# Kernel tuning notes

Measured on AMD Instinct MI355X. Metric: run time of the kernel, lower is better.

Reference implementation:

```python
"""Two-layer chunk-causal hybrid encoder trunk (post-norm, DeepNorm residual scaling).

Each layer:
  mixers run in parallel on the normalised stream x (B,S,D):
    A forgetting attention (FoX), B Griffin recurrent block (conv + RG-LRU, GeLU gate),
    C stick-breaking attention, D chunked band attention with learned clipped relative bias.
  One combined input projection feeds all four mixers. Each branch output is projected to
  D_MODEL and scaled by a per-channel sigmoid gate computed from x. The gated sum goes
  through one output projection.
  x <- LN(alpha*x + mixer(x));  x <- LN(alpha*x + W2 relu(W1 x)^2)
Input x: (BATCH, SEQ, D_MODEL) float32. Output: (BATCH, SEQ, D_MODEL).
"""
import jax, jax.numpy as jnp
from jax import lax

D_MODEL = 2048
BATCH = 1
SEQ = 8192
DEPTH = 2

CHUNK = 64
Q_BLOCK = 128
HEAD_DIM = 128
N_BRANCH = 4
BRANCH_WIDTH = D_MODEL // N_BRANCH
N_HEADS = BRANCH_WIDTH // HEAD_DIM
LRU_WIDTH = BRANCH_WIDTH
LRU_BLOCKS = N_HEADS
LRU_BLOCK = LRU_WIDTH // LRU_BLOCKS
CONV_WIDTH = 4
LRU_C = 8.0
LOOKBACK_CHUNKS = 8
BAND_CHUNKS = LOOKBACK_CHUNKS + 1
REL_CLIP = 256
REL_TABLE = REL_CLIP + CHUNK
D_FF = 4 * D_MODEL
ALPHA = (2.0 * DEPTH) ** 0.25
BETA = (8.0 * DEPTH) ** -0.25
LN_EPS = 1e-5

IN_SIZES = (
    BRANCH_WIDTH, BRANCH_WIDTH, BRANCH_WIDTH, N_HEADS,
    LRU_WIDTH, LRU_WIDTH,
    BRANCH_WIDTH, BRANCH_WIDTH, BRANCH_WIDTH,
    BRANCH_WIDTH, BRANCH_WIDTH, BRANCH_WIDTH,
)
D_IN = sum(IN_SIZES)


F32 = jnp.float32


def layer_norm(x, g, b):
    xf = x.astype(F32)
    mu = jnp.mean(xf, axis=-1, keepdims=True)
    var = jnp.mean(jnp.square(xf - mu), axis=-1, keepdims=True)
    y = (xf - mu) * lax.rsqrt(var + LN_EPS) * g.astype(F32) + b.astype(F32)
    return y.astype(x.dtype)


def split_cols(u, sizes):
    outs, off = [], 0
    for n in sizes:
        outs.append(u[..., off:off + n])
        off += n
    return outs


def heads(t):
    b, s, _ = t.shape
    return t.reshape(b, s, N_HEADS, HEAD_DIM)


def fox_attention(q, k, v, f_logit):
    """Forgetting attention. q,k,v: (B,S,H,Dh); f_logit: (B,S,H). Frame-causal (s <= t)."""
    B, S, H, Dh = q.shape
    nb = S // Q_BLOCK
    cum_f = jnp.cumsum(jax.nn.log_sigmoid(f_logit.astype(F32)), axis=1)
    cum_f_k = cum_f.transpose(0, 2, 1)
    qb = q.reshape(B, nb, Q_BLOCK, H, Dh).transpose(1, 0, 2, 3, 4)
    fb = cum_f.reshape(B, nb, Q_BLOCK, H).transpose(1, 0, 3, 2)
    kpos = jnp.arange(S)
    scale = Dh ** -0.5

    def block(args):
        i, qi, fi = args
        s = jnp.einsum('bqhd,bkhd->bhqk', qi, k).astype(F32) * scale
        s = s + fi[..., :, None] - cum_f_k[:, :, None, :]
        qpos = i * Q_BLOCK + jnp.arange(Q_BLOCK)
        s = jnp.where(kpos[None, :] <= qpos[:, None], s, -jnp.inf)
        p = jax.nn.softmax(s, axis=-1)
        return jnp.einsum('bhqk,bkhd->bqhd', p.astype(v.dtype), v)

    out = lax.map(block, (jnp.arange(nb), qb, fb))
    return out.transpose(1, 0, 2, 3, 4).reshape(B, S, H * Dh)


def stick_breaking_attention(q, k, v):
    """Stick-breaking attention, strictly causal (s < t). q,k,v: (B,S,H,Dh)."""
    B, S, H, Dh = q.shape
    nb = S // Q_BLOCK
    qb = q.reshape(B, nb, Q_BLOCK, H, Dh).transpose(1, 0, 2, 3, 4)
    kpos = jnp.arange(S)
    scale = Dh ** -0.5

    def block(args):
        i, qi = args
        z = jnp.einsum('bqhd,bkhd->bhqk', qi, k).astype(F32) * scale
        qpos = i * Q_BLOCK + jnp.arange(Q_BLOCK)
        mask = kpos[None, :] < qpos[:, None]
        log_1m_beta = jnp.where(mask, jax.nn.log_sigmoid(-z), 0.0)
        later = lax.cumsum(log_1m_beta, axis=3, reverse=True) - log_1m_beta
        a = jnp.where(mask, jnp.exp(jax.nn.log_sigmoid(z) + later), 0.0)
        return jnp.einsum('bhqk,bkhd->bqhd', a.astype(v.dtype), v)

    out = lax.map(block, (jnp.arange(nb), qb))
    return out.transpose(1, 0, 2, 3, 4).reshape(B, S, H * Dh)


def chunk_band_attention(q, k, v, rel_bias):
    """Each frame attends to its own chunk and the previous LOOKBACK_CHUNKS chunks.
    q,k,v: (B,S,H,Dh); rel_bias: (H, REL_TABLE) indexed by clipped distance t - s."""
    B, S, H, Dh = q.shape
    nc = S // CHUNK
    qc = q.reshape(B, nc, CHUNK, H, Dh)
    pad = ((0, 0), (LOOKBACK_CHUNKS, 0), (0, 0), (0, 0), (0, 0))
    kc = jnp.pad(k.reshape(B, nc, CHUNK, H, Dh), pad)
    vc = jnp.pad(v.reshape(B, nc, CHUNK, H, Dh), pad)
    kband = jnp.concatenate([kc[:, j:j + nc] for j in range(BAND_CHUNKS)], axis=2)
    vband = jnp.concatenate([vc[:, j:j + nc] for j in range(BAND_CHUNKS)], axis=2)
    kidx = jnp.arange(BAND_CHUNKS * CHUNK)
    dist = LOOKBACK_CHUNKS * CHUNK + jnp.arange(CHUNK)[:, None] - kidx[None, :]
    ridx = jnp.clip(dist, -(CHUNK - 1), REL_CLIP) + (CHUNK - 1)
    bias = rel_bias.astype(F32)[:, ridx]
    chunk_of_slot = jnp.arange(nc)[:, None] - LOOKBACK_CHUNKS + jnp.arange(BAND_CHUNKS)[None, :]
    valid = jnp.repeat(chunk_of_slot >= 0, CHUNK, axis=1)
    s = jnp.einsum('bcqhd,bckhd->bchqk', qc, kband).astype(F32) * (Dh ** -0.5)
    s = s + bias[None, None]
    s = jnp.where(valid[None, :, None, None, :], s, -jnp.inf)
    p = jax.nn.softmax(s, axis=-1)
    out = jnp.einsum('bchqk,bckhd->bcqhd', p.astype(v.dtype), vband)
    return out.reshape(B, S, H * Dh)


def recurrent_branch(xr, yr, conv_w, conv_b, w_r, b_r, w_i, b_i, lam):
    """Griffin recurrent block: causal depthwise conv -> RG-LRU, times GeLU gate. (B,S,W)."""
    B, S, W = xr.shape
    xp = jnp.pad(xr, ((0, 0), (CONV_WIDTH - 1, 0), (0, 0)))
    xc = conv_b
    for j in range(CONV_WIDTH):
        xc = xc + xp[:, j:j + S] * conv_w[j]
    xg = xc.reshape(B, S, LRU_BLOCKS, LRU_BLOCK)
    r = jax.nn.sigmoid(jnp.einsum('bsnc,ncd->bsnd', xg, w_r).reshape(B, S, W) + b_r)
    gi = jax.nn.sigmoid(jnp.einsum('bsnc,ncd->bsnd', xg, w_i).reshape(B, S, W) + b_i)
    log_a = LRU_C * r.astype(F32) * jax.nn.log_sigmoid(lam.astype(F32))
    a = jnp.exp(log_a)
    inp = jnp.sqrt(-jnp.expm1(2.0 * log_a)) * (gi * xc).astype(F32)

    def combine(left, right):
        a1, b1 = left
        a2, b2 = right
        return a1 * a2, a2 * b1 + b2

    _, h = lax.associative_scan(combine, (a, inp), axis=1)
    return h.astype(xr.dtype) * jax.nn.gelu(yr)


def setup_inputs(seed: int = 0) -> dict:
    key = jax.random.key(seed)
    ks = jax.random.split(key, 24)
    L, D, Wb = DEPTH, D_MODEL, BRANCH_WIDTH

    def nrm(k, shape, scale):
        return jax.random.normal(k, shape, F32) * scale

    u = jax.random.uniform(ks[9], (L, LRU_WIDTH), F32, 0.9, 0.999)
    a0 = u ** (1.0 / LRU_C)
    lru_lambda = jnp.log(a0) - jnp.log1p(-a0)
    return {
        "x": nrm(ks[0], (BATCH, SEQ, D), 1.0),
        "ln_in_g": 1.0 + nrm(ks[1], (D,), 0.02),
        "ln_in_b": nrm(ks[2], (D,), 0.02),
        "w_in": nrm(ks[3], (L, D, D_IN), D ** -0.5),
        "b_forget": 3.0 + nrm(ks[4], (L, N_HEADS), 0.5),
        "conv_w": nrm(ks[5], (L, CONV_WIDTH, LRU_WIDTH), CONV_WIDTH ** -0.5),
        "conv_b": nrm(ks[6], (L, LRU_WIDTH), 0.02),
        "w_r": nrm(ks[7], (L, LRU_BLOCKS, LRU_BLOCK, LRU_BLOCK), LRU_BLOCK ** -0.5),
        "b_r": nrm(ks[8], (L, LRU_WIDTH), 0.02),
        "w_i": nrm(ks[10], (L, LRU_BLOCKS, LRU_BLOCK, LRU_BLOCK), LRU_BLOCK ** -0.5),
        "b_i": nrm(ks[11], (L, LRU_WIDTH), 0.02),
        "lru_lambda": lru_lambda,
        "rel_bias": nrm(ks[12], (L, N_HEADS, REL_TABLE), 0.1),
        "w_branch": nrm(ks[13], (L, N_BRANCH, Wb, D), Wb ** -0.5),
        "w_gate": nrm(ks[14], (L, N_BRANCH, D, D), D ** -0.5),
        "b_gate": nrm(ks[15], (L, N_BRANCH, D), 0.02),
        "w_out": nrm(ks[16], (L, D, D), BETA * D ** -0.5),
        "ln1_g": 1.0 + nrm(ks[17], (L, D), 0.02),
        "ln1_b": nrm(ks[18], (L, D), 0.02),
        "w_ff1": nrm(ks[19], (L, D, D_FF), D ** -0.5),
        "w_ff2": nrm(ks[20], (L, D_FF, D), BETA * D_FF ** -0.5),
        "ln2_g": 1.0 + nrm(ks[21], (L, D), 0.02),
        "ln2_b": nrm(ks[22], (L, D), 0.02),
    }


def reference(x, ln_in_g, ln_in_b, w_in, b_forget, conv_w, conv_b, w_r, b_r, w_i, b_i,
              lru_lambda, rel_bias, w_branch, w_gate, b_gate, w_out, ln1_g, ln1_b,
              w_ff1, w_ff2, ln2_g, ln2_b):
    x = layer_norm(x, ln_in_g, ln_in_b)
    for l in range(DEPTH):
        u = x @ w_in[l]
        (fq, fk, fv, ff, rx, ry, sq, sk, sv, cq, ck, cv) = split_cols(u, IN_SIZES)
        o_fox = fox_attention(heads(fq), heads(fk), heads(fv), ff + b_forget[l])
        o_lru = recurrent_branch(rx, ry, conv_w[l], conv_b[l], w_r[l], b_r[l],
                                 w_i[l], b_i[l], lru_lambda[l])
        o_sb = stick_breaking_attention(heads(sq), heads(sk), heads(sv))
        o_ch = chunk_band_attention(heads(cq), heads(ck), heads(cv), rel_bias[l])
        merged = None
        for g, o in enumerate((o_fox, o_lru, o_sb, o_ch)):
            gate = jax.nn.sigmoid(x @ w_gate[l, g] + b_gate[l, g])
            term = gate * (o @ w_branch[l, g])
            merged = term if merged is None else merged + term
        x = layer_norm(ALPHA * x + merged @ w_out[l], ln1_g[l], ln1_b[l])
        hid = jnp.square(jax.nn.relu(x @ w_ff1[l]))
        x = layer_norm(ALPHA * x + hid @ w_ff2[l], ln2_g[l], ln2_b[l])
    return x
```

## Files before the change

kernel.hip:

```cpp
#include <hip/hip_runtime.h>
#include <hip/hip_cooperative_groups.h>
#include <cstdio>
#include <cstdint>
namespace cg = cooperative_groups;
__device__ __forceinline__ int tid_fresh() { int t = threadIdx.x; asm volatile("" : "+v"(t)); return t; }
namespace pg8 {
#define PG8_LAS __attribute__((address_space(3)))
typedef unsigned short bf16_t;
typedef short bf16x8 __attribute__((ext_vector_type(8)));
typedef float f32x4 __attribute__((ext_vector_type(4)));
typedef unsigned u32x4 __attribute__((ext_vector_type(4)));
constexpr int BM = 256, BK = 64, HALF = 128, HTB = HALF * BK * 2  , STAGE_BYTES = 8 * HTB, NXCD = 8, WGM = 8;

__host__ __device__ __forceinline__ int lds_byte(int r, int c) { const int st = (r >> 4) * 2 + (c >> 5), rr = r & 15, cc = c & 31, ob = rr * 64 + cc * 2; return st * 1024 + (ob ^ (((ob >> 9) & 1) << 5)); }
__host__ __device__ __forceinline__ void stage_rc(int b, int& R, int& C) { const int st = b / 1024, sb = b % 1024, swz = sb ^ (((sb >> 9) & 1) << 5); R = (st >> 1) * 16 + swz / 64; C = (st & 1) * 32 + (swz % 64) / 2; }
__host__ __device__ __forceinline__ int perm32(int rho) { const int n = rho >> 4, i = rho & 15; return 8 * (i >> 2) + 4 * n + (i & 3); }

struct Unit { int pm, pn; };
struct Gemm { const bf16_t* A; const bf16_t* Bt; int M, N, K; };

struct StaticOrder {
    int nM, nN, nwg, G, c;
    __host__ __device__ void init(int M, int N, int G_, int c_) { nM = M / BM; nN = N / BM; nwg = nM * nN; G = G_; c = c_; }
    __host__ __device__ bool next(int i, Unit& u) const {
        const long L = (long)i * G + c; if (L >= nwg) return false;
        int wgid = (int)L; { const int q = nwg / NXCD, r = nwg % NXCD, xcd = wgid % NXCD, off = wgid / NXCD; wgid = (xcd < r ? xcd * (q + 1) : r * (q + 1) + (xcd - r) * q) + off; }
        const int nig = WGM * nN, gid = wgid / nig, fm = gid * WGM, gsz = (nM - fm) < WGM ? (nM - fm) : WGM;
        u.pm = fm + ((wgid % nig) % gsz); u.pn = (wgid % nig) / gsz; return true;
    }
    __device__ __forceinline__ void a_ready(const Unit&) const {}
    __device__ __forceinline__ void done(const Unit&) const {}
};

__device__ __forceinline__ unsigned cvt_pk_bf16(float lo, float hi) { unsigned r; asm volatile("v_cvt_pk_bf16_f32 %0, %1, %2" : "=v"(r) : "v"(lo), "v"(hi)); return r; }
__device__ __forceinline__ unsigned pk_bf16(float lo, float hi) { typedef float f2 __attribute__((ext_vector_type(2))); typedef __bf16 b2 __attribute__((ext_vector_type(2))); f2 v = {lo, hi}; b2 b = __builtin_convertvector(v, b2); return __builtin_bit_cast(unsigned, b); }
__device__ __forceinline__ float sigmoidf_(float x) { return __builtin_amdgcn_rcpf(1.0f + __builtin_amdgcn_exp2f(-1.4426950408889634f * x)); }
constexpr int LDU_ = 5632, NG_ = 8192;
struct EpiIn {
    static constexpr bool PERM = true, AFTER_DRAIN = false;
    bf16_t* U; bf16_t* G; const float* bgate; unsigned* kc2max; float c2;
    __device__ __forceinline__ void operator()(const f32x4 (&acc)[2][2][4][2], const Unit& u, int wr, int wc, int fr, int fq) const {
        const int row0 = u.pm * BM + wr * 64 + fr;
        if (u.pn < 22) {
            const bool isq = (u.pn < 2) || (u.pn == 10) || (u.pn == 11) || (u.pn == 16) || (u.pn == 17);
            const float sc = isq ? c2 : 1.0f;
            const int col0 = u.pn * BM + wc * 32 + 8 * fq;
#pragma unroll
            for (int ai = 0; ai < 2; ++ai)
#pragma unroll
                for (int m = 0; m < 4; ++m) { bf16_t* rowp = U + (size_t)(row0 + ai * HALF + m * 16) * LDU_ + col0;
#pragma unroll
                    for (int bj = 0; bj < 2; ++bj) { const f32x4 v0 = acc[ai][bj][m][0] * sc, v1 = acc[ai][bj][m][1] * sc; u32x4 w;
                        w.x = pk_bf16(v0[0], v0[1]); w.y = pk_bf16(v0[2], v0[3]); w.z = pk_bf16(v1[0], v1[1]); w.w = pk_bf16(v1[2], v1[3]); *(u32x4*)(rowp + bj * HALF) = w; } }
            if (u.pn == 2 || u.pn == 3) {
#pragma unroll
                for (int bj = 0; bj < 2; ++bj) { float mx = 0.f;
#pragma unroll
                    for (int ai = 0; ai < 2; ++ai)
#pragma unroll
                        for (int m = 0; m < 4; ++m) { const f32x4 a = acc[ai][bj][m][0], b = acc[ai][bj][m][1];
                            float s = (a[0] * a[0] + a[1] * a[1]) + (a[2] * a[2] + a[3] * a[3]) + (b[0] * b[0] + b[1] * b[1]) + (b[2] * b[2] + b[3] * b[3]);
                            s += __shfl_xor(s, 16); s += __shfl_xor(s, 32); mx = fmaxf(mx, s); }
                    mx = fmaxf(mx, __shfl_xor(mx, 1)); mx = fmaxf(mx, __shfl_xor(mx, 2)); mx = fmaxf(mx, __shfl_xor(mx, 4)); mx = fmaxf(mx, __shfl_xor(mx, 8));
                    if (fr == 0 && fq == 0) atomicMax(kc2max + ((u.pn - 2) * 2 + bj) * 4 + wc, __float_as_uint(mx)); }
            }
        } else {
            const int gcol0 = (u.pn - 22) * BM + wc * 32 + 8 * fq;
#pragma unroll
            for (int bj = 0; bj < 2; ++bj) { const f32x4 b0 = *(const f32x4*)(bgate + gcol0 + bj * HALF), b1 = *(const f32x4*)(bgate + gcol0 + bj * HALF + 4);
#pragma unroll
                for (int ai = 0; ai < 2; ++ai)
#pragma unroll
                    for (int m = 0; m < 4; ++m) { const f32x4 v0 = acc[ai][bj][m][0] + b0, v1 = acc[ai][bj][m][1] + b1; u32x4 w;
                        w.x = pk_bf16(sigmoidf_(v0[0]), sigmoidf_(v0[1])); w.y = pk_bf16(sigmoidf_(v0[2]), sigmoidf_(v0[3]));
                        w.z = pk_bf16(sigmoidf_(v1[0]), sigmoidf_(v1[1])); w.w = pk_bf16(sigmoidf_(v1[2]), sigmoidf_(v1[3]));
                        *(u32x4*)(G + (size_t)(row0 + ai * HALF + m * 16) * NG_ + gcol0 + bj * HALF) = w; } }
        }
    }
};
struct EpiBranch {
    static constexpr bool PERM = true, AFTER_DRAIN = false;
    const bf16_t* G; float* MF; bf16_t* MB;
    __device__ __forceinline__ void operator()(const f32x4 (&acc)[2][2][4][2], const Unit& u, int wr, int wc, int fr, int fq) const {
        const int g = u.pm >> 5, pmr = u.pm & 31, pnr = u.pn & 7;
        const int row0 = pmr * BM + wr * 64 + fr, col0 = pnr * BM + wc * 32 + 8 * fq;
#pragma unroll
        for (int ai = 0; ai < 2; ++ai)
#pragma unroll
            for (int m = 0; m < 4; ++m) { const size_t row = (size_t)(row0 + ai * HALF + m * 16);
#pragma unroll
                for (int bj = 0; bj < 2; ++bj) { const int col = col0 + bj * HALF;
                    const u32x4 gw = *(const u32x4*)(G + row * NG_ + g * 2048 + col);
                    f32x4 g0, g1; g0[0] = __uint_as_float(gw.x << 16); g0[1] = __uint_as_float(gw.x & 0xffff0000u); g0[2] = __uint_as_float(gw.y << 16); g0[3] = __uint_as_float(gw.y & 0xffff0000u);
                    g1[0] = __uint_as_float(gw.z << 16); g1[1] = __uint_as_float(gw.z & 0xffff0000u); g1[2] = __uint_as_float(gw.w << 16); g1[3] = __uint_as_float(gw.w & 0xffff0000u);
                    f32x4 v0 = acc[ai][bj][m][0] * g0, v1 = acc[ai][bj][m][1] * g1;
                    float* mf = MF + row * 2048 + col;
                    if (g > 0) { v0 += *(const f32x4*)mf; v1 += *(const f32x4*)(mf + 4); }
                    if (g < 3) { *(f32x4*)mf = v0; *(f32x4*)(mf + 4) = v1; }
                    else { u32x4 w; w.x = pk_bf16(v0[0], v0[1]); w.y = pk_bf16(v0[2], v0[3]); w.z = pk_bf16(v1[0], v1[1]); w.w = pk_bf16(v1[2], v1[3]); *(u32x4*)(MB + row * 2048 + col) = w; } } }
    }
};
struct BranchOrder {
    int G, c;
    __device__ bool next(int i, Unit& u) const { const int tile = (i >> 2) * G + c; if (tile >= 256) return false; const int g = i & 3; u.pm = g * 32 + (tile >> 3); u.pn = g * 8 + (tile & 7); return true; }
    __device__ __forceinline__ void a_ready(const Unit&) const {}
    __device__ __forceinline__ void done(const Unit&) const {}
};
struct EpiResid {
    static constexpr bool PERM = false, AFTER_DRAIN = false;
    const float* X; float* Y; float alpha;
    __device__ __forceinline__ void operator()(const f32x4 (&acc)[2][2][4][2], const Unit& u, int wr, int wc, int fr, int fq) const {
        const int row0 = u.pm * BM + wr * 64 + fr, col0 = u.pn * BM + wc * 32 + 4 * fq;
#pragma unroll
        for (int ai = 0; ai < 2; ++ai)
#pragma unroll
            for (int m = 0; m < 4; ++m) { const size_t off = (size_t)(row0 + ai * HALF + m * 16) * 2048 + col0;
#pragma unroll
                for (int bj = 0; bj < 2; ++bj)
#pragma unroll
                    for (int n = 0; n < 2; ++n) { const f32x4 x = *(const f32x4*)(X + off + bj * HALF + n * 16); *(f32x4*)(Y + off + bj * HALF + n * 16) = x * alpha + acc[ai][bj][m][n]; } }
    }
};
struct EpiRelu2 {
    static constexpr bool PERM = true, AFTER_DRAIN = false;
    bf16_t* H;
    __device__ __forceinline__ void operator()(const f32x4 (&acc)[2][2][4][2], const Unit& u, int wr, int wc, int fr, int fq) const {
        const int row0 = u.pm * BM + wr * 64 + fr, col0 = u.pn * BM + wc * 32 + 8 * fq;
#pragma unroll
        for (int ai = 0; ai < 2; ++ai)
#pragma unroll
            for (int m = 0; m < 4; ++m) { bf16_t* rowp = H + (size_t)(row0 + ai * HALF + m * 16) * 8192 + col0;
#pragma unroll
                for (int bj = 0; bj < 2; ++bj) { f32x4 v0 = acc[ai][bj][m][0], v1 = acc[ai][bj][m][1];
#pragma unroll
                    for (int e = 0; e < 4; ++e) { const float a = fmaxf(v0[e], 0.f), b = fmaxf(v1[e], 0.f); v0[e] = a * a; v1[e] = b * b; }
                    u32x4 w; w.x = pk_bf16(v0[0], v0[1]); w.y = pk_bf16(v0[2], v0[3]); w.z = pk_bf16(v1[0], v1[1]); w.w = pk_bf16(v1[2], v1[3]); *(u32x4*)(rowp + bj * HALF) = w; } }
    }
};

template <class Epi, class Sched, bool ALIGN_EPI = false, bool SP2 = false>
__device__ __forceinline__ void gemm_phase(PG8_LAS unsigned char* lds, const Gemm g, const Sched& S, const Epi& E) {
    const int tid = tid_fresh(), wid = __builtin_amdgcn_readfirstlane(tid >> 6), lane = tid & 63, wr = wid >> 2, wc = wid & 3, fr = lane & 15, fq = lane >> 4;
    const int K = g.K, nt = K / BK;
    unsigned voffA[2], voffB[2];
#pragma unroll
    for (int i = 0; i < 2; ++i) { int R, C; stage_rc(tid * 16 + i * 8192, R, C); const int Rb = Epi::PERM ? ((R & ~31) + perm32(R & 31)) : R;
        voffA[i] = (unsigned)(R * K + C) * 2u; voffB[i] = (unsigned)(Rb * K + C) * 2u; }
    const size_t kstep = (size_t)(BK * 2);
    const size_t hstep = (size_t)HALF * K * 2;
    const size_t tstep = 2 * hstep;
    const unsigned ldsw = (unsigned)wid * 1024u;
    const int aoff = lds_byte(wr * 64 + fr, fq * 8), boff = lds_byte(wc * 32 + fr, fq * 8);
#define PG8_SA(b, h) (((b) * 2 + (h)) * HTB)
#define PG8_SB(b, h) ((4 + (b) * 2 + (h)) * HTB)
#define PG8_STAGE(bufoff, gbase, voff) do { _Pragma("unroll") for (int _i = 0; _i < 2; ++_i) \
        __builtin_amdgcn_global_load_lds((const unsigned*)((const char*)(gbase) + (voff)[_i]), (PG8_LAS unsigned*)(lds + (bufoff) + ldsw + _i * 8192), 16, 0, 0); } while (0)
#define PG8_LDA(dst, b, h) do { _Pragma("unroll") for (int m = 0; m < 4; ++m) _Pragma("unroll") for (int k = 0; k < 2; ++k) dst[m][k] = *(const PG8_LAS bf16x8*)(lds + PG8_SA(b, h) + aoff + m * 2048 + k * 1024); } while (0)
#define PG8_LDB(dst, b, h) do { _Pragma("unroll") for (int n = 0; n < 2; ++n) _Pragma("unroll") for (int k = 0; k < 2; ++k) dst[n][k] = *(const PG8_LAS bf16x8*)(lds + PG8_SB(b, h) + boff + n * 2048 + k * 1024); } while (0)
#define PG8_MMA(ai, bj, At, Bt) do { __builtin_amdgcn_s_setprio(1); _Pragma("unroll") for (int m = 0; m < 4; ++m) _Pragma("unroll") for (int n = 0; n < 2; ++n) _Pragma("unroll") for (int k = 0; k < 2; ++k) \
        acc[ai][bj][m][n] = __builtin_amdgcn_mfma_f32_16x16x32_bf16(Bt[n][k], At[m][k], acc[ai][bj][m][n], 0, 0, 0); __builtin_amdgcn_s_setprio(0); } while (0)
#define PG8_WAIT_V(n) asm volatile("s_waitcnt vmcnt(" #n ")" ::: "memory")
#define PG8_WAIT_L(n) asm volatile("s_waitcnt lgkmcnt(" #n ")" ::: "memory")
#define PG8_BAR __builtin_amdgcn_s_barrier()
#define PG8_SCHED __builtin_amdgcn_sched_barrier(0)
    Unit cur, nxt; int ui = 0;
    if (!S.next(0, cur)) return;
    f32x4 acc[2][2][4][2];
#pragma unroll
    for (int a = 0; a < 2; ++a)
#pragma unroll
        for (int b = 0; b < 2; ++b)
#pragma unroll
            for (int m = 0; m < 4; ++m)
#pragma unroll
                for (int n = 0; n < 2; ++n) acc[a][b][m][n] = (f32x4){0.f, 0.f, 0.f, 0.f};
    bf16x8 At[4][2], B0[2][2], B1[2][2];
    const char* cA = (const char*)g.A + (size_t)cur.pm * tstep; const char* cB = (const char*)g.Bt + (size_t)cur.pn * tstep;
    S.a_ready(cur);
    if constexpr (SP2) {
        PG8_STAGE(PG8_SB(0, 0), cB, voffB); PG8_STAGE(PG8_SB(0, 1), cB + hstep, voffB); PG8_STAGE(PG8_SA(0, 0), cA, voffA); PG8_STAGE(PG8_SA(0, 1), cA + hstep, voffA);
        if (wr == 1) PG8_BAR;
        PG8_WAIT_V(2); PG8_BAR;
// ... 89 lines not shown
                 WS_OALL = 351 * MiB, WS_MFY = 383 * MiB, WS_MB = 447 * MiB, WS_XN = 479 * MiB, WS_LF = 511 * MiB, WS_F2 = 511 * MiB + 256 * 1024, WS_PUB = 512 * MiB, WS_END = 513 * MiB;
constexpr int LDS_BYTES = 147456;
constexpr int NUNITS_MIX = 1024 + 3 * 128;

__device__ __forceinline__ unsigned f2bf(float f) { unsigned u = __builtin_bit_cast(unsigned, f); return (u + 0x7fffu + ((u >> 16) & 1u)) >> 16; }
__device__ __forceinline__ unsigned pk2(float lo, float hi) { return f2bf(lo) | (f2bf(hi) << 16); }
__device__ __forceinline__ float bf2f(unsigned short h) { return __uint_as_float((unsigned)h << 16); }
__device__ __forceinline__ float wave_sum(float v) {
#pragma unroll
    for (int o = 1; o < 64; o <<= 1) v += __shfl_xor(v, o);
    return v;
}
#define XB_TMO      128
#define XB_XCNT(j)  (256  + 64 * (j))
#define XB_XSUB(j)  (1280 + 64 * (j))
#define XB_XGEN(j)  (2304 + 64 * (j))
#define XB_TOP      3328
#define XB_TOPGEN   3392
#define XCD_BAR_WORDS 3456
#define XB_SPIN_CAP (1u << 18)

__device__ __forceinline__ unsigned xb_ld(unsigned* p)              { return __hip_atomic_load(p, __ATOMIC_RELAXED, __HIP_MEMORY_SCOPE_AGENT); }
__device__ __forceinline__ unsigned xb_add(unsigned* p, unsigned v) { return __hip_atomic_fetch_add(p, v, __ATOMIC_RELAXED, __HIP_MEMORY_SCOPE_AGENT); }
__device__ __forceinline__ unsigned xb_xcc_id() { return (unsigned)__builtin_amdgcn_s_getreg((3 << 11) | 20) & 0xFu; }
#define XB_SPIN(cond, bar) do { unsigned _sp = 0; while (cond) { __builtin_amdgcn_s_sleep(1); \
    if ((++_sp & 255u) == 0u) { if (xb_ld(&(bar)[XB_TMO])) break; if (_sp > XB_SPIN_CAP) { atomicAdd(&(bar)[XB_TMO], 1u); break; } } } } while (0)

struct XcdBarrier {
    unsigned* bar; unsigned x;
    volatile LAS unsigned* st;
};

__device__ __forceinline__ XcdBarrier xcd_barrier_post(unsigned* bar, volatile LAS unsigned* st) {
    XcdBarrier b; b.bar = bar; b.x = xb_xcc_id(); b.st = st;
    if (threadIdx.x == 0) (void)xb_add(&bar[XB_XCNT(b.x)], 1u);
    return b;
}
__device__ __forceinline__ void xcd_barrier_complete(unsigned* bar, unsigned x, unsigned& nloc, unsigned& nx) {
    const unsigned G = gridDim.x * gridDim.y * gridDim.z;
    unsigned sum, cnt, mine, sp = 0u;
    for (;;) {
        sum = 0u; cnt = 0u; mine = 0u;
#pragma unroll
        for (unsigned j = 0; j < 16; ++j) { const unsigned c = xb_ld(&bar[XB_XCNT(j)]); sum += c; cnt += (c > 0u) ? 1u : 0u; mine = (j == x) ? c : mine; }
        if (sum == G) break;
        __builtin_amdgcn_s_sleep(1);
        if ((++sp & 255u) == 0u) { if (xb_ld(&bar[XB_TMO])) break; if (sp > XB_SPIN_CAP) { atomicAdd(&bar[XB_TMO], 1u); break; } }
    }
    nloc = mine > 0u ? mine : 1u; nx = cnt > 0u ? cnt : 1u;
}

__device__ __forceinline__ void xcd_barrier(const XcdBarrier& b) {
    asm volatile("s_waitcnt vmcnt(0)" ::: "memory");
    __syncthreads();
    if (threadIdx.x == 0) {
        unsigned* bar = b.bar;
        __builtin_amdgcn_s_waitcnt(0);
        unsigned nloc = b.st[0], nx = b.st[1];
        if (nloc == 0u) { xcd_barrier_complete(bar, b.x, nloc, nx); b.st[0] = nloc; b.st[1] = nx; }
        const unsigned old = xb_add(&bar[XB_XSUB(b.x)], 1u);
        const unsigned gen = old / nloc;
        if (old + 1u == (gen + 1u) * nloc) {
            __builtin_amdgcn_fence(__ATOMIC_RELEASE, "agent");
            asm volatile("s_waitcnt vmcnt(0)" ::: "memory");
            const unsigned og = xb_add(&bar[XB_TOP], 1u);
            const unsigned tg = og / nx;
            if (og + 1u == (tg + 1u) * nx) xb_add(&bar[XB_TOPGEN], 1u);
            else XB_SPIN(xb_ld(&bar[XB_TOPGEN]) == tg, bar);
            __builtin_amdgcn_fence(__ATOMIC_ACQUIRE, "agent");
            xb_add(&bar[XB_XGEN(b.x)], 1u);
            asm volatile("s_waitcnt vmcnt(0)" ::: "memory");
        } else {
            XB_SPIN(xb_ld(&bar[XB_XGEN(b.x)]) == gen, bar);
            __builtin_amdgcn_fence(__ATOMIC_ACQUIRE, "agent");
            asm volatile("s_waitcnt vmcnt(0)" ::: "memory");
        }
    }
    __syncthreads();
}


__device__ __forceinline__ float log_sigmoid(float x) { return fminf(x, 0.f) - log1pf(expf(-fabsf(x))); }

__device__ __forceinline__ void transpose_item(const float* __restrict__ W, int ldw, int col0, int k0, bf16_t* __restrict__ WT, int K, int row0, LAS float* scr, int lane) {
#pragma unroll 8
    for (int i = 0; i < 32; ++i) { const int kk = 2 * i + (lane >> 5); scr[kk * 33 + (lane & 31)] = W[(size_t)(k0 + kk) * ldw + col0 + (lane & 31)]; }
    asm volatile("s_waitcnt lgkmcnt(0)" ::: "memory");
    const int c = lane & 7;
#pragma unroll
    for (int j = 0; j < 4; ++j) { const int n = (lane >> 3) + 8 * j; const LAS float* s = scr + (8 * c) * 33 + n;
        u32x4 o; o.x = pk2(s[0 * 33], s[1 * 33]); o.y = pk2(s[2 * 33], s[3 * 33]); o.z = pk2(s[4 * 33], s[5 * 33]); o.w = pk2(s[6 * 33], s[7 * 33]);
        *(u32x4*)(WT + (size_t)(row0 + n) * K + k0 + 8 * c) = o; }
    asm volatile("s_waitcnt lgkmcnt(0)" ::: "memory");
}
struct Ptrs {
    const float *x, *ln_in_g, *ln_in_b, *w_in, *b_forget, *conv_w, *conv_b, *w_r, *b_r, *w_i, *b_i, *lam, *rel_bias, *w_branch, *w_gate, *b_gate, *w_out, *ln1_g, *ln1_b, *w_ff1, *w_ff2, *ln2_g, *ln2_b;
    float* out; unsigned char* ws;
};
struct Args { const float* in[23]; float* out; unsigned char* ws; };
typedef const Args __attribute__((address_space(4))) * KArgP;
__device__ __forceinline__ KArgP kargs() { KArgP p = (KArgP)__builtin_amdgcn_kernarg_segment_ptr(); asm volatile("" : "+s"(p)); return p; }
__device__ __forceinline__ void convert_weights(const Ptrs& P, int l, LAS unsigned char* lds, int gw, int ngw, int wave, int lane) {
    LAS float* scr = (LAS float*)(lds + wave * 16384);
    bf16_t* WIN = (bf16_t*)(P.ws + WS_WIN); bf16_t* WB = (bf16_t*)(P.ws + WS_WB); bf16_t* WO = (bf16_t*)(P.ws + WS_WO); bf16_t* W1 = (bf16_t*)(P.ws + WS_W1); bf16_t* W2 = (bf16_t*)(P.ws + WS_W2);
    constexpr int I_IN = 32 * 176, I_G = 4 * 32 * 64, I_B = 4 * 8 * 64, I_O = 32 * 64, I_1 = 32 * 256, I_2 = 128 * 64, NIT = I_IN + I_G + I_B + I_O + I_1 + I_2;
    for (int it = gw; it < NIT; it += ngw) {
        int r = it;
        if (r < I_IN) { const int kb = r / 176, nb = r % 176, d = 32 * nb; transpose_item(P.w_in + (size_t)l * DM * DIN, DIN, d < 1536 ? d : d + 4, 64 * kb, WIN, DM, d, scr, lane); continue; } r -= I_IN;
        if (r < I_G) { const int g = r / 2048, q = r % 2048, kb = q / 64, nb = q % 64; transpose_item(P.w_gate + (size_t)(l * 4 + g) * DM * DM, DM, 32 * nb, 64 * kb, WIN, DM, LDU + g * 2048 + 32 * nb, scr, lane); continue; } r -= I_G;
        if (r < I_B) { const int g = r / 512, q = r % 512, kb = q / 64, nb = q % 64; transpose_item(P.w_branch + (size_t)(l * 4 + g) * WBR * DM, DM, 32 * nb, 64 * kb, WB + (size_t)g * DM * WBR, WBR, 32 * nb, scr, lane); continue; } r -= I_B;
        if (r < I_O) { const int kb = r / 64, nb = r % 64; transpose_item(P.w_out + (size_t)l * DM * DM, DM, 32 * nb, 64 * kb, WO, DM, 32 * nb, scr, lane); continue; } r -= I_O;
        if (r < I_1) { const int kb = r / 256, nb = r % 256; transpose_item(P.w_ff1 + (size_t)l * DM * DFF, DFF, 32 * nb, 64 * kb, W1, DM, 32 * nb, scr, lane); continue; } r -= I_1;
        { const int kb = r / 64, nb = r % 64; transpose_item(P.w_ff2 + (size_t)l * DFF * DM, DM, 32 * nb, 64 * kb, W2, DFF, 32 * nb, scr, lane); }
    }
}
__device__ __forceinline__ void ln_rows(const float* __restrict__ src, const float* __restrict__ g, const float* __restrict__ b, float* __restrict__ dx, bf16_t* __restrict__ dxn,
                                        const float* __restrict__ wf, const float* __restrict__ bfg, float* __restrict__ lf, int gw, int ngw, int lane) {
    for (int row = gw; row < SEQ; row += ngw) {
        const float* sr = src + (size_t)row * DM + 4 * lane;
        f32x4 v[8]; float s = 0.f;
#pragma unroll
        for (int j = 0; j < 8; ++j) { v[j] = *(const f32x4*)(sr + 256 * j); s += (v[j][0] + v[j][1]) + (v[j][2] + v[j][3]); }
        const float mean = wave_sum(s) * (1.f / DM); float s2 = 0.f;
#pragma unroll
        for (int j = 0; j < 8; ++j) { v[j] = v[j] - mean; s2 += (v[j][0] * v[j][0] + v[j][1] * v[j][1]) + (v[j][2] * v[j][2] + v[j][3] * v[j][3]); }
        const float rstd = 1.0f / sqrtf(wave_sum(s2) * (1.f / DM) + LN_EPS);
        f32x4 dacc = {0.f, 0.f, 0.f, 0.f};
#pragma unroll
        for (int j = 0; j < 8; ++j) { const int c = 4 * lane + 256 * j; const f32x4 gg = *(const f32x4*)(g + c), bb = *(const f32x4*)(b + c);
            const f32x4 y = v[j] * rstd * gg + bb; v[j] = y;
            *(f32x4*)(dx + (size_t)row * DM + c) = y;
            u32x2 o; o.x = pk2(y[0], y[1]); o.y = pk2(y[2], y[3]); *(u32x2*)(dxn + (size_t)row * DM + c) = o; }
        if (wf) {
#pragma unroll
            for (int j = 0; j < 8; ++j) { const float* wp = wf + (size_t)(4 * lane + 256 * j) * DIN;
                const f32x4 w0 = *(const f32x4*)(wp), w1 = *(const f32x4*)(wp + DIN), w2 = *(const f32x4*)(wp + 2 * DIN), w3 = *(const f32x4*)(wp + 3 * DIN);
                dacc += w0 * v[j][0]; dacc += w1 * v[j][1]; dacc += w2 * v[j][2]; dacc += w3 * v[j][3];
                asm volatile("" ::: "memory"); } }
        if (wf) { float d0 = wave_sum(dacc[0]), d1 = wave_sum(dacc[1]), d2 = wave_sum(dacc[2]), d3 = wave_sum(dacc[3]);
            if (lane == 0) { f32x4 o; o[0] = log_sigmoid(d0 + bfg[0]); o[1] = log_sigmoid(d1 + bfg[1]); o[2] = log_sigmoid(d2 + bfg[2]); o[3] = log_sigmoid(d3 + bfg[3]); *(f32x4*)(lf + (size_t)row * 4) = o; } }
    }
}
__device__ __forceinline__ void cumsum_f(const float* lf, float* F2, LAS unsigned char* lds, int tid) {
    LAS f32x4* part = (LAS f32x4*)lds;
    const int lane = tid & 63, wv = tid >> 6;
    f32x4 v[16]; f32x4 s = {0.f, 0.f, 0.f, 0.f};
#pragma unroll
    for (int i = 0; i < 16; ++i) { v[i] = *(const f32x4*)(lf + (size_t)(16 * tid + i) * 4); s += v[i]; }
    f32x4 inc = s;
#pragma unroll
    for (int o = 1; o < 64; o <<= 1) { f32x4 n; n[0] = __shfl_up(inc[0], o); n[1] = __shfl_up(inc[1], o); n[2] = __shfl_up(inc[2], o); n[3] = __shfl_up(inc[3], o); if (lane >= o) inc += n; }
    if (lane == 63) part[wv] = inc;
    __syncthreads();
    f32x4 run = inc - s;
    for (int j = 0; j < wv; ++j) run += part[j];
    f32x4 o0[4], o1[4], o2[4], o3[4];
#pragma unroll
    for (int i = 0; i < 16; ++i) { run += v[i]; o0[i >> 2][i & 3] = run[0] * LOG2E; o1[i >> 2][i & 3] = run[1] * LOG2E; o2[i >> 2][i & 3] = run[2] * LOG2E; o3[i >> 2][i & 3] = run[3] * LOG2E; }
#pragma unroll
    for (int q = 0; q < 4; ++q) { *(f32x4*)(F2 + 0 * SEQ + 16 * tid + 4 * q) = o0[q]; *(f32x4*)(F2 + 1 * SEQ + 16 * tid + 4 * q) = o1[q]; *(f32x4*)(F2 + 2 * SEQ + 16 * tid + 4 * q) = o2[q]; *(f32x4*)(F2 + 3 * SEQ + 16 * tid + 4 * q) = o3[q]; }
    __syncthreads();
}
constexpr int A_K = 0, A_V = 32768, A_F2K = 65536, A_BIAS = 66048, A_FLAGS = 67328, A_UNIT = 67456;
__device__ __forceinline__ int offb(int row, int ch) { return 256 * row + 16 * (ch ^ (((row & 3) << 2) | ((row >> 2) & 3))); }
__device__ __forceinline__ s16x4 vtr(LAS const unsigned char* p) { return __builtin_bit_cast(s16x4, __builtin_amdgcn_ds_read_tr16_b64_v4i16((LAS s16x4*)p)); }
#define MFMA32(a, b, c) __builtin_amdgcn_mfma_f32_32x32x16_bf16((a), (b), (c), 0, 0, 0)
template <int S> __device__ __forceinline__ bf16x8 pack8(const f32x16& x) {
    u32x4 p; p.x = pg8::pk_bf16(x[8 * S], x[8 * S + 1]); p.y = pg8::pk_bf16(x[8 * S + 2], x[8 * S + 3]); p.z = pg8::pk_bf16(x[8 * S + 4], x[8 * S + 5]); p.w = pg8::pk_bf16(x[8 * S + 6], x[8 * S + 7]);
    return __builtin_bit_cast(bf16x8, p);
}
constexpr float FOX_TH2 = 60.0f;
constexpr float SB_RMIN = 1e-20f;

template <int MODE  >
__device__ __forceinline__ void attn_unit(LAS unsigned char* lds, const bf16_t* __restrict__ Qp, const bf16_t* __restrict__ Kp, const bf16_t* __restrict__ Vp, bf16_t* __restrict__ Op,
                                          const int qb, const float* __restrict__ F2h, const float* __restrict__ relb, const float kbnd) {
    const int tid = tid_fresh(), lane = tid & 63, w = __builtin_amdgcn_readfirstlane(tid >> 6), r = lane & 31, hh = lane >> 5;
    const int twmin = qb * 256 + w * 32, twmax = twmin + 31, t = twmin + r;
    bf16x8 qf[8];
    { const bf16_t* qrow = Qp + (size_t)t * LDU + 8 * hh;
#pragma unroll
      for (int kk = 0; kk < 8; ++kk) qf[kk] = *(const bf16x8*)(qrow + 16 * kk); }
    f32x16 O[4];
#pragma unroll
    for (int d = 0; d < 4; ++d)
#pragma unroll
        for (int i = 0; i < 16; ++i) O[d][i] = 0.f;
    float m = -INFINITY, l = 0.f, R = 1.f, f2q = 0.f, qn = 0.f;
    if (MODE == 0) { f2q = F2h[t]; float s = 0.f;
#pragma unroll
        for (int kk = 0; kk < 8; ++kk)
#pragma unroll
            for (int j = 0; j < 8; ++j) { const float v = bf2f((unsigned short)qf[kk][j]); s += v * v; }
        s += __shfl_xor(s, 32); qn = sqrtf(s) * kbnd; }
    LAS float* biasL = (LAS float*)(lds + A_BIAS);
    LAS unsigned* flags = (LAS unsigned*)(lds + A_FLAGS);
    if (MODE == 2) { for (int i = tid; i < 320; i += 512) biasL[i] = relb[i] * LOG2E; }
    const int jhi = 4 * qb + 3, jlo = (MODE == 2) ? (4 * qb - 8 > 0 ? 4 * qb - 8 : 0) : 0;
    const int srow = tid >> 4, sch = tid & 15, soff0 = offb(srow, sch), soff1 = offb(srow + 32, sch);
    const bf16_t* kg = Kp + (size_t)srow * LDU + 8 * sch; const bf16_t* vg = Vp + (size_t)srow * LDU + 8 * sch;
    u32x4 kr0, kr1, vr0, vr1; float f2r = 0.f;
#define A_LOADT(jt) do { const size_t o_ = (size_t)(jt) * 64 * LDU; kr0 = *(const u32x4*)(kg + o_); kr1 = *(const u32x4*)(kg + o_ + 32 * LDU); vr0 = *(const u32x4*)(vg + o_); vr1 = *(const u32x4*)(vg + o_ + 32 * LDU); \
        if (MODE == 0 && tid < 64) f2r = F2h[(jt) * 64 + tid]; } while (0)
#define A_STORET(b) do { *(LAS u32x4*)(lds + A_K + (b) * 16384 + soff0) = kr0; *(LAS u32x4*)(lds + A_K + (b) * 16384 + soff1) = kr1; *(LAS u32x4*)(lds + A_V + (b) * 16384 + soff0) = vr0; *(LAS u32x4*)(lds + A_V + (b) * 16384 + soff1) = vr1; \
        if (MODE == 0 && tid < 64) ((LAS float*)(lds + A_F2K + (b) * 256))[tid] = f2r; } while (0)
    A_LOADT(jhi); A_STORET(0);
    __syncthreads();
    const int xk = ((r & 3) << 2) | ((r >> 2) & 3);
    const int li = lane & 15, tq = li >> 2, tp = li & 3, rh = (lane >> 4) & 1;
    int buf = 0, it = 0; bool wdone = false;
    for (int jt = jhi; jt >= jlo; --jt, ++it) {
        const bool more = jt > jlo;
        if (more) A_LOADT(jt - 1);
        const int kb = jt * 64;
        bool active;
        if (MODE == 0) active = (kb <= twmax) && !wdone;
        else if (MODE == 1) active = (kb < twmax) && !wdone;
        else { const int cw = 4 * qb + (w >> 1); active = (jt <= cw) && (jt >= cw - 8); }
        if (active) {
            LAS const unsigned char* Kb = lds + A_K + buf * 16384; LAS const unsigned char* Vb = lds + A_V + buf * 16384;
            f32x16 X[2];
#pragma unroll
            for (int i = 0; i < 16; ++i) { X[0][i] = 0.f; X[1][i] = 0.f; }
#pragma unroll
            for (int kk = 0; kk < 8; ++kk) { const int o = 256 * r + 16 * ((2 * kk + hh) ^ xk);
                const bf16x8 k0 = *(LAS const bf16x8*)(Kb + o), k1 = *(LAS const bf16x8*)(Kb + o + 8192);
                X[0] = MFMA32(k0, qf[kk], X[0]); X[1] = MFMA32(k1, qf[kk], X[1]); }
            if (MODE == 0 || MODE == 2) {
                float mx = -INFINITY;
                if (MODE == 0) { LAS const float* f2k = (LAS const float*)(lds + A_F2K + buf * 256); const bool needmask = (kb + 63 > twmin);
#pragma unroll
                    for (int b = 0; b < 2; ++b)
#pragma unroll
                        for (int g = 0; g < 4; ++g) { const f32x4 fk = *(LAS const f32x4*)(f2k + 32 * b + 8 * g + 4 * hh);
#pragma unroll
                            for (int c = 0; c < 4; ++c) { float s = X[b][4 * g + c] + (f2q - fk[c]); if (needmask && (kb + 32 * b + 8 * g + 4 * hh + c > t)) s = -INFINITY; X[b][4 * g + c] = s; mx = fmaxf(mx, s); } }
                } else {
#pragma unroll
                    for (int b = 0; b < 2; ++b)
#pragma unroll
                        for (int i = 0; i < 16; ++i) { const int key = kb + 32 * b + 8 * (i >> 2) + 4 * hh + (i & 3); int dist = t - key; dist = dist < -63 ? -63 : (dist > 256 ? 256 : dist);
                            const float s = X[b][i] + biasL[dist + 63]; X[b][i] = s; mx = fmaxf(mx, s); }
                }
                mx = fmaxf(mx, __shfl_xor(mx, 32));
                const float mnew = fmaxf(m, mx), msafe = (mnew == -INFINITY) ? 0.f : mnew;
                const float alpha = __builtin_amdgcn_exp2f(m - msafe);
                float ps = 0.f;
#pragma unroll
                for (int b = 0; b < 2; ++b)
#pragma unroll
                    for (int i = 0; i < 16; ++i) { const float p = __builtin_amdgcn_exp2f(X[b][i] - msafe); X[b][i] = p; ps += p; }
                l = l * alpha + ps; m = mnew;
                if (!__all(alpha == 1.0f)) {
#pragma unroll
// ... 252 lines not shown
```

Baseline: 2.922 ms.

## Store branch partial sums in bf16, double-issue weight transposes, lower FoX threshold

```diff
diff --git a/kernel.hip b/kernel.hip
--- a/kernel.hip
+++ b/kernel.hip
@@ -94,10 +94,12 @@
                     f32x4 g0, g1; g0[0] = __uint_as_float(gw.x << 16); g0[1] = __uint_as_float(gw.x & 0xffff0000u); g0[2] = __uint_as_float(gw.y << 16); g0[3] = __uint_as_float(gw.y & 0xffff0000u);
                     g1[0] = __uint_as_float(gw.z << 16); g1[1] = __uint_as_float(gw.z & 0xffff0000u); g1[2] = __uint_as_float(gw.w << 16); g1[3] = __uint_as_float(gw.w & 0xffff0000u);
                     f32x4 v0 = acc[ai][bj][m][0] * g0, v1 = acc[ai][bj][m][1] * g1;
-                    float* mf = MF + row * 2048 + col;
-                    if (g > 0) { v0 += *(const f32x4*)mf; v1 += *(const f32x4*)(mf + 4); }
-                    if (g < 3) { *(f32x4*)mf = v0; *(f32x4*)(mf + 4) = v1; }
-                    else { u32x4 w; w.x = pk_bf16(v0[0], v0[1]); w.y = pk_bf16(v0[2], v0[3]); w.z = pk_bf16(v1[0], v1[1]); w.w = pk_bf16(v1[2], v1[3]); *(u32x4*)(MB + row * 2048 + col) = w; } } }
+                    bf16_t* mf = (bf16_t*)MF + row * 2048 + col;
+                    if (g > 0) { const u32x4 pw = *(const u32x4*)mf;
+                        v0[0] += __uint_as_float(pw.x << 16); v0[1] += __uint_as_float(pw.x & 0xffff0000u); v0[2] += __uint_as_float(pw.y << 16); v0[3] += __uint_as_float(pw.y & 0xffff0000u);
+                        v1[0] += __uint_as_float(pw.z << 16); v1[1] += __uint_as_float(pw.z & 0xffff0000u); v1[2] += __uint_as_float(pw.w << 16); v1[3] += __uint_as_float(pw.w & 0xffff0000u); }
+                    u32x4 w; w.x = pk_bf16(v0[0], v0[1]); w.y = pk_bf16(v0[2], v0[3]); w.z = pk_bf16(v1[0], v1[1]); w.w = pk_bf16(v1[2], v1[3]);
+                    if (g < 3) *(u32x4*)mf = w; else *(u32x4*)(MB + row * 2048 + col) = w; } }
     }
 };
 struct BranchOrder {
@@ -353,15 +355,20 @@
 
 __device__ __forceinline__ float log_sigmoid(float x) { return fminf(x, 0.f) - log1pf(expf(-fabsf(x))); }
 
-__device__ __forceinline__ void transpose_item(const float* __restrict__ W, int ldw, int col0, int k0, bf16_t* __restrict__ WT, int K, int row0, LAS float* scr, int lane) {
-#pragma unroll 8
-    for (int i = 0; i < 32; ++i) { const int kk = 2 * i + (lane >> 5); scr[kk * 33 + (lane & 31)] = W[(size_t)(k0 + kk) * ldw + col0 + (lane & 31)]; }
+struct TrItem { const float* src; bf16_t* dst; int ldw, K; };
+__device__ __forceinline__ void tr_load(const TrItem& it, float (&v)[32], int lane) {
+#pragma unroll
+    for (int i = 0; i < 32; ++i) v[i] = it.src[(size_t)(2 * i + (lane >> 5)) * it.ldw + (lane & 31)];
+}
+__device__ __forceinline__ void tr_finish(const TrItem& it, const float (&v)[32], LAS float* scr, int lane) {
+#pragma unroll
+    for (int i = 0; i < 32; ++i) scr[(2 * i + (lane >> 5)) * 33 + (lane & 31)] = v[i];
     asm volatile("s_waitcnt lgkmcnt(0)" ::: "memory");
     const int c = lane & 7;
 #pragma unroll
     for (int j = 0; j < 4; ++j) { const int n = (lane >> 3) + 8 * j; const LAS float* s = scr + (8 * c) * 33 + n;
         u32x4 o; o.x = pk2(s[0 * 33], s[1 * 33]); o.y = pk2(s[2 * 33], s[3 * 33]); o.z = pk2(s[4 * 33], s[5 * 33]); o.w = pk2(s[6 * 33], s[7 * 33]);
-        *(u32x4*)(WT + (size_t)(row0 + n) * K + k0 + 8 * c) = o; }
+        *(u32x4*)(it.dst + (size_t)n * it.K + 8 * c) = o; }
     asm volatile("s_waitcnt lgkmcnt(0)" ::: "memory");
 }
 struct Ptrs {
@@ -371,18 +378,26 @@
 struct Args { const float* in[23]; float* out; unsigned char* ws; };
 typedef const Args __attribute__((address_space(4))) * KArgP;
 __device__ __forceinline__ KArgP kargs() { KArgP p = (KArgP)__builtin_amdgcn_kernarg_segment_ptr(); asm volatile("" : "+s"(p)); return p; }
+__device__ __forceinline__ TrItem tr_decode(const Ptrs& P, int l, int r) {
+    bf16_t* WIN = (bf16_t*)(P.ws + WS_WIN); bf16_t* WB = (bf16_t*)(P.ws + WS_WB); bf16_t* WO = (bf16_t*)(P.ws + WS_WO); bf16_t* W1 = (bf16_t*)(P.ws + WS_W1); bf16_t* W2 = (bf16_t*)(P.ws + WS_W2);
+    constexpr int I_IN = 32 * 176, I_G = 4 * 32 * 64, I_B = 4 * 8 * 64, I_O = 32 * 64, I_1 = 32 * 256;
+    TrItem it;
+    if (r < I_IN) { const int kb = r / 176, nb = r % 176, d = 32 * nb; it.ldw = DIN; it.K = DM; it.src = P.w_in + (size_t)l * DM * DIN + (size_t)(64 * kb) * DIN + (d < 1536 ? d : d + 4); it.dst = WIN + (size_t)d * DM + 64 * kb; return it; } r -= I_IN;
+    if (r < I_G) { const int g = r / 2048, q = r % 2048, kb = q / 64, nb = q % 64; it.ldw = DM; it.K = DM; it.src = P.w_gate + (size_t)(l * 4 + g) * DM * DM + (size_t)(64 * kb) * DM + 32 * nb; it.dst = WIN + (size_t)(LDU + g * 2048 + 32 * nb) * DM + 64 * kb; return it; } r -= I_G;
+    if (r < I_B) { const int g = r / 512, q = r % 512, kb = q / 64, nb = q % 64; it.ldw = DM; it.K = WBR; it.src = P.w_branch + (size_t)(l * 4 + g) * WBR * DM + (size_t)(64 * kb) * DM + 32 * nb; it.dst = WB + (size_t)g * DM * WBR + (size_t)(32 * nb) * WBR + 64 * kb; return it; } r -= I_B;
+    if (r < I_O) { const int kb = r / 64, nb = r % 64; it.ldw = DM; it.K = DM; it.src = P.w_out + (size_t)l * DM * DM + (size_t)(64 * kb) * DM + 32 * nb; it.dst = WO + (size_t)(32 * nb) * DM + 64 * kb; return it; } r -= I_O;
+    if (r < I_1) { const int kb = r / 256, nb = r % 256; it.ldw = DFF; it.K = DM; it.src = P.w_ff1 + (size_t)l * DM * DFF + (size_t)(64 * kb) * DFF + 32 * nb; it.dst = W1 + (size_t)(32 * nb) * DM + 64 * kb; return it; } r -= I_1;
+    { const int kb = r / 64, nb = r % 64; it.ldw = DM; it.K = DFF; it.src = P.w_ff2 + (size_t)l * DFF * DM + (size_t)(64 * kb) * DM + 32 * nb; it.dst = W2 + (size_t)(32 * nb) * DFF + 64 * kb; return it; }
+}
 __device__ __forceinline__ void convert_weights(const Ptrs& P, int l, LAS unsigned char* lds, int gw, int ngw, int wave, int lane) {
-    LAS float* scr = (LAS float*)(lds + wave * 16384);
-    bf16_t* WIN = (bf16_t*)(P.ws + WS_WIN); bf16_t* WB = (bf16_t*)(P.ws + WS_WB); bf16_t* WO = (bf16_t*)(P.ws + WS_WO); bf16_t* W1 = (bf16_t*)(P.ws + WS_W1); bf16_t* W2 = (bf16_t*)(P.ws + WS_W2);
-    constexpr int I_IN = 32 * 176, I_G = 4 * 32 * 64, I_B = 4 * 8 * 64, I_O = 32 * 64, I_1 = 32 * 256, I_2 = 128 * 64, NIT = I_IN + I_G + I_B + I_O + I_1 + I_2;
-    for (int it = gw; it < NIT; it += ngw) {
-        int r = it;
-        if (r < I_IN) { const int kb = r / 176, nb = r % 176, d = 32 * nb; transpose_item(P.w_in + (size_t)l * DM * DIN, DIN, d < 1536 ? d : d + 4, 64 * kb, WIN, DM, d, scr, lane); continue; } r -= I_IN;
-        if (r < I_G) { const int g = r / 2048, q = r % 2048, kb = q / 64, nb = q % 64; transpose_item(P.w_gate + (size_t)(l * 4 + g) * DM * DM, DM, 32 * nb, 64 * kb, WIN, DM, LDU + g * 2048 + 32 * nb, scr, lane); continue; } r -= I_G;
-        if (r < I_B) { const int g = r / 512, q = r % 512, kb = q / 64, nb = q % 64; transpose_item(P.w_branch + (size_t)(l * 4 + g) * WBR * DM, DM, 32 * nb, 64 * kb, WB + (size_t)g * DM * WBR, WBR, 32 * nb, scr, lane); continue; } r -= I_B;
-        if (r < I_O) { const int kb = r / 64, nb = r % 64; transpose_item(P.w_out + (size_t)l * DM * DM, DM, 32 * nb, 64 * kb, WO, DM, 32 * nb, scr, lane); continue; } r -= I_O;
-        if (r < I_1) { const int kb = r / 256, nb = r % 256; transpose_item(P.w_ff1 + (size_t)l * DM * DFF, DFF, 32 * nb, 64 * kb, W1, DM, 32 * nb, scr, lane); continue; } r -= I_1;
-        { const int kb = r / 64, nb = r % 64; transpose_item(P.w_ff2 + (size_t)l * DFF * DM, DM, 32 * nb, 64 * kb, W2, DFF, 32 * nb, scr, lane); }
+    LAS float* scr0 = (LAS float*)(lds + wave * 17408); LAS float* scr1 = scr0 + 2176;
+    constexpr int NIT = 32 * 176 + 4 * 32 * 64 + 4 * 8 * 64 + 32 * 64 + 32 * 256 + 128 * 64;
+    for (int it = gw; it < NIT; it += 2 * ngw) {
+        const bool two = (it + ngw) < NIT;
+        const TrItem a = tr_decode(P, l, it); const TrItem b = tr_decode(P, l, two ? it + ngw : it);
+        float va[32], vb[32];
+        tr_load(a, va, lane); if (two) tr_load(b, vb, lane);
+        tr_finish(a, va, scr0, lane); if (two) tr_finish(b, vb, scr1, lane);
     }
 }
 __device__ __forceinline__ void ln_rows(const float* __restrict__ src, const float* __restrict__ g, const float* __restrict__ b, float* __restrict__ dx, bf16_t* __restrict__ dxn,
@@ -440,7 +455,7 @@
     u32x4 p; p.x = pg8::pk_bf16(x[8 * S], x[8 * S + 1]); p.y = pg8::pk_bf16(x[8 * S + 2], x[8 * S + 3]); p.z = pg8::pk_bf16(x[8 * S + 4], x[8 * S + 5]); p.w = pg8::pk_bf16(x[8 * S + 6], x[8 * S + 7]);
     return __builtin_bit_cast(bf16x8, p);
 }
-constexpr float FOX_TH2 = 60.0f;
+constexpr float FOX_TH2 = 44.0f;
 constexpr float SB_RMIN = 1e-20f;
 
 template <int MODE  >
```

Result: faster. 2.793 ms (-4.4%).
